# Performance work log

Measured on AMD Instinct MI355X. Metric: run time of the kernel, lower is better.

The kernel has to match this reference:

```python
"""Hybrid chunk-causal streaming-encoder trunk: DEPTH post-norm (DeepNorm) layers.

Each layer:
  h = x @ w_in  (one combined input projection whose columns are partitioned into
                 the MLA head group and the retention head group)
  a = MLA head group (8 heads, low-rank q / kv compression, decoupled rotary key,
      block-causal chunk mask, softmax over 128-query blocks)        -> (B,S,1024)
  r = retention head group (4 heads, multi-scale exponential decay,
      chunkwise-recurrent form, GroupNorm, swish gate)               -> (B,S,1024)
  x = LayerNorm(ALPHA * x + concat(a, r) @ w_out)
  x = LayerNorm(ALPHA * x + SwiGLU(x))

Inputs:  x (BATCH, SEQ, D_MODEL) float32, positions (BATCH, SEQ) int32,
         per-layer parameters stacked on a leading DEPTH axis.
Output:  (BATCH, SEQ, D_MODEL).
"""
import jax, jax.numpy as jnp
from jax import lax

D_MODEL = 2048
BATCH = 4
SEQ = 4096
DEPTH = 2

CHUNK = 64
Q_BLOCK = 128
MLA_HEADS = 8
MLA_Q_LORA = 512
MLA_KV_LORA = 256
MLA_NOPE_DIM = 128
MLA_ROPE_DIM = 64
MLA_V_DIM = 128
RET_HEADS = 4
RET_QK_DIM = 256
RET_V_DIM = 256
MIX_WIDTH = MLA_HEADS * MLA_V_DIM + RET_HEADS * RET_V_DIM
D_FF = -(-(8 * D_MODEL) // (3 * 256)) * 256
ROPE_THETA = 10000.0
LN_EPS = 1e-5
RMS_EPS = 1e-6
GN_EPS = 1e-5
ALPHA = (2 * DEPTH) ** 0.25
BETA = (8 * DEPTH) ** -0.25
IN_SIZES = (MLA_Q_LORA, MLA_KV_LORA, MLA_ROPE_DIM,
            RET_HEADS * RET_QK_DIM, RET_HEADS * RET_QK_DIM,
            RET_HEADS * RET_V_DIM, RET_HEADS * RET_V_DIM)
D_IN = sum(IN_SIZES)


def layer_norm(x, g, b):
    xf = x.astype(jnp.float32)
    mu = xf.mean(-1, keepdims=True)
    var = jnp.square(xf - mu).mean(-1, keepdims=True)
    return ((xf - mu) * lax.rsqrt(var + LN_EPS) * g + b).astype(x.dtype)


def rms_norm(x, g):
    xf = x.astype(jnp.float32)
    return (xf * lax.rsqrt(jnp.square(xf).mean(-1, keepdims=True) + RMS_EPS) * g).astype(x.dtype)


def rope_tables(positions, dim):
    inv_freq = ROPE_THETA ** (-jnp.arange(0, dim, 2, dtype=jnp.float32) / dim)
    ang = positions.astype(jnp.float32)[..., None] * inv_freq
    return jnp.cos(ang), jnp.sin(ang)


def apply_rope(t, cos, sin):
    tf = t.astype(jnp.float32)
    half = t.shape[-1] // 2
    t1, t2 = tf[..., :half], tf[..., half:]
    c, s = cos[:, :, None, :], sin[:, :, None, :]
    return jnp.concatenate([t1 * c - t2 * s, t2 * c + t1 * s], axis=-1).astype(t.dtype)


def split_columns(h):
    parts, start = [], 0
    for size in IN_SIZES:
        parts.append(h[..., start:start + size])
        start += size
    return parts


def mla_group(c_q, c_kv, k_rope, cos, sin, q_norm_g, kv_norm_g, w_uq, w_ukv):
    B, S, _ = c_q.shape
    H = MLA_HEADS
    q = (rms_norm(c_q, q_norm_g) @ w_uq).reshape(B, S, H, MLA_NOPE_DIM + MLA_ROPE_DIM)
    q_nope = q[..., :MLA_NOPE_DIM]
    q_rope = apply_rope(q[..., MLA_NOPE_DIM:], cos, sin)
    kv = (rms_norm(c_kv, kv_norm_g) @ w_ukv).reshape(B, S, H, MLA_NOPE_DIM + MLA_V_DIM)
    k_nope, v = kv[..., :MLA_NOPE_DIM], kv[..., MLA_NOPE_DIM:]
    k_r = apply_rope(k_rope[:, :, None, :], cos, sin)[:, :, 0, :]
    scale = (MLA_NOPE_DIM + MLA_ROPE_DIM) ** -0.5
    chunk_id = jnp.arange(S) // CHUNK
    neg = jnp.finfo(jnp.float32).min
    outs = []
    for blk in range(S // Q_BLOCK):
        q0 = blk * Q_BLOCK
        kend = q0 + Q_BLOCK
        s = (jnp.einsum('bqhd,bkhd->bhqk', q_nope[:, q0:kend], k_nope[:, :kend])
             + jnp.einsum('bqhr,bkr->bhqk', q_rope[:, q0:kend], k_r[:, :kend]))
        s = s.astype(jnp.float32) * scale
        mask = chunk_id[q0:kend, None] >= chunk_id[None, :kend]
        s = jnp.where(mask[None, None], s, neg)
        p = jax.nn.softmax(s, axis=-1).astype(v.dtype)
        outs.append(jnp.einsum('bhqk,bkhd->bqhd', p, v[:, :kend]))
    o = jnp.concatenate(outs, axis=1)
    return o.reshape(B, S, H * MLA_V_DIM)


def retention_group(rq, rk, rv, rg, cos, sin, gn_g, gn_b):
    B, S, _ = rq.shape
    H, DK, DV, L = RET_HEADS, RET_QK_DIM, RET_V_DIM, CHUNK
    NC = S // L
    f32 = jnp.float32
    q = apply_rope(rq.reshape(B, S, H, DK), cos, sin).astype(f32) * (DK ** -0.5)
    k = apply_rope(rk.reshape(B, S, H, DK), cos, sin).astype(f32)
    v = rv.reshape(B, S, H, DV).astype(f32)
    q = q.reshape(B, NC, L, H, DK)
    k = k.reshape(B, NC, L, H, DK)
    v = v.reshape(B, NC, L, H, DV)
    log_gamma = jnp.log1p(-jnp.exp2(-5.0 - jnp.arange(H, dtype=f32)))
    idx = jnp.arange(L, dtype=f32)
    intra_decay = jnp.exp(log_gamma[:, None, None] * jnp.abs(idx[:, None] - idx[None, :]))
    scores = jnp.einsum('bcnhd,bcmhd->bchnm', q, k) * intra_decay[None, None]
    o_intra = jnp.einsum('bchnm,bcmhe->bcnhe', scores, v)
    q_decay = jnp.exp(log_gamma[:, None] * (idx + 1.0))[None]
    k_decay = jnp.exp(log_gamma[:, None] * (L - 1.0 - idx))
    chunk_decay = jnp.exp(log_gamma * L)
    q_decay = q_decay[0]

    def step(state, inp):
        qc, kc, vc = inp
        o_inter = jnp.einsum('bnhd,hn,bhde->bnhe', qc, q_decay, state)
        state = (state * chunk_decay[None, :, None, None]
                 + jnp.einsum('bmhd,hm,bmhe->bhde', kc, k_decay, vc))
        return state, o_inter

    state0 = jnp.zeros((B, H, DK, DV), f32)
    xs = (q.transpose(1, 0, 2, 3, 4), k.transpose(1, 0, 2, 3, 4), v.transpose(1, 0, 2, 3, 4))
    _, o_inter = lax.scan(step, state0, xs)
    o = (o_intra + o_inter.transpose(1, 0, 2, 3, 4)).reshape(B, S, H, DV)
    mu = o.mean(-1, keepdims=True)
    var = jnp.square(o - mu).mean(-1, keepdims=True)
    o = ((o - mu) * lax.rsqrt(var + GN_EPS)).reshape(B, S, H * DV) * gn_g + gn_b
    o = jax.nn.silu(rg.astype(f32)) * o
    return o.astype(rq.dtype)


def setup_inputs(seed: int = 0) -> dict:
    key = jax.random.key(seed)
    ks = list(jax.random.split(key, 24))
    f32 = jnp.float32

    def nrm(k, shape, scale):
        return jax.random.normal(k, shape, f32) * scale

    x = jax.random.normal(ks[0], (BATCH, SEQ, D_MODEL), f32)
    start = jax.random.randint(ks[1], (BATCH, 1), 0, 4096, dtype=jnp.int32)
    positions = (start + jnp.arange(SEQ, dtype=jnp.int32)[None, :]).astype(jnp.int32)
    return {
        "x": x,
        "positions": positions,
        "ln_in_g": 1.0 + nrm(ks[2], (D_MODEL,), 0.02),
        "ln_in_b": nrm(ks[3], (D_MODEL,), 0.02),
        "w_in": nrm(ks[4], (DEPTH, D_MODEL, D_IN), D_MODEL ** -0.5),
        "q_norm_g": 1.0 + nrm(ks[5], (DEPTH, MLA_Q_LORA), 0.02),
        "kv_norm_g": 1.0 + nrm(ks[6], (DEPTH, MLA_KV_LORA), 0.02),
        "w_uq": nrm(ks[7], (DEPTH, MLA_Q_LORA, MLA_HEADS * (MLA_NOPE_DIM + MLA_ROPE_DIM)), MLA_Q_LORA ** -0.5),
        "w_ukv": nrm(ks[8], (DEPTH, MLA_KV_LORA, MLA_HEADS * (MLA_NOPE_DIM + MLA_V_DIM)), MLA_KV_LORA ** -0.5),
        "ret_gn_g": 1.0 + nrm(ks[9], (DEPTH, RET_HEADS * RET_V_DIM), 0.02),
        "ret_gn_b": nrm(ks[10], (DEPTH, RET_HEADS * RET_V_DIM), 0.02),
        "w_out": nrm(ks[11], (DEPTH, MIX_WIDTH, D_MODEL), (MIX_WIDTH ** -0.5) * BETA),
        "ln1_g": 1.0 + nrm(ks[12], (DEPTH, D_MODEL), 0.02),
        "ln1_b": nrm(ks[13], (DEPTH, D_MODEL), 0.02),
        "w_gate": nrm(ks[14], (DEPTH, D_MODEL, D_FF), D_MODEL ** -0.5),
        "w_up": nrm(ks[15], (DEPTH, D_MODEL, D_FF), D_MODEL ** -0.5),
        "w_down": nrm(ks[16], (DEPTH, D_FF, D_MODEL), (D_FF ** -0.5) * BETA),
        "ln2_g": 1.0 + nrm(ks[17], (DEPTH, D_MODEL), 0.02),
        "ln2_b": nrm(ks[18], (DEPTH, D_MODEL), 0.02),
    }


def reference(x, positions, ln_in_g, ln_in_b, w_in, q_norm_g, kv_norm_g, w_uq, w_ukv,
              ret_gn_g, ret_gn_b, w_out, ln1_g, ln1_b, w_gate, w_up, w_down, ln2_g, ln2_b):
    cos_m, sin_m = rope_tables(positions, MLA_ROPE_DIM)
    cos_r, sin_r = rope_tables(positions, RET_QK_DIM)
    x = layer_norm(x, ln_in_g, ln_in_b)
    for l in range(DEPTH):
        h = x @ w_in[l]
        c_q, c_kv, k_rope, rq, rk, rv, rg = split_columns(h)
        a = mla_group(c_q, c_kv, k_rope, cos_m, sin_m, q_norm_g[l], kv_norm_g[l], w_uq[l], w_ukv[l])
        r = retention_group(rq, rk, rv, rg, cos_r, sin_r, ret_gn_g[l], ret_gn_b[l])
        mix = jnp.concatenate([a, r], axis=-1) @ w_out[l]
        x = layer_norm(ALPHA * x + mix, ln1_g[l], ln1_b[l])
        f = (jax.nn.silu(x @ w_gate[l]) * (x @ w_up[l])) @ w_down[l]
        x = layer_norm(ALPHA * x + f, ln2_g[l], ln2_b[l])
    return x
```

## Files before the change

kernel.hip:

```cpp
#include <hip/hip_runtime.h>
#include <hip/hip_cooperative_groups.h>
#include <cstdio>
#include <cstdint>
namespace cg = cooperative_groups;

typedef float f32x16 __attribute__((ext_vector_type(16)));
typedef unsigned u32x2 __attribute__((ext_vector_type(2)));
typedef float f32x2_t __attribute__((ext_vector_type(2)));
typedef __bf16 bf16x2_t __attribute__((ext_vector_type(2)));
__device__ __forceinline__ unsigned pk2(float lo, float hi) { f32x2_t v = {lo, hi}; bf16x2_t b = __builtin_convertvector(v, bf16x2_t); return __builtin_bit_cast(unsigned, b); }
__device__ __forceinline__ float bf_lo(unsigned w) { return __uint_as_float(w << 16); }
__device__ __forceinline__ float bf_hi(unsigned w) { return __uint_as_float(w & 0xffff0000u); }

constexpr int TOK = 16384, SEQ = 4096, DM = 2048, DFF = 5632;
constexpr float ALPHA = 1.4142135623730951f;
constexpr float QSCALE = 0.10411754627697264f;
__device__ __forceinline__ float lg2gamma(int h) { return h == 0 ? -0.04580368961312479f : h == 1 ? -0.02272007650008353f : h == 2 ? -0.011315313227834146f : -0.005646563141142063f; }
__device__ __forceinline__ float shx(float v, int mask, int lane) { return __int_as_float(__builtin_amdgcn_ds_bpermute((lane ^ mask) << 2, __float_as_int(v))); }
namespace pg8 {
#define PG8_LAS __attribute__((address_space(3)))
typedef unsigned short bf16_t;
typedef short bf16x8 __attribute__((ext_vector_type(8)));
typedef float f32x4 __attribute__((ext_vector_type(4)));
typedef unsigned u32x4 __attribute__((ext_vector_type(4)));
// ... 340 lines not shown
#undef PG8_SA
#undef PG8_SB
#undef PG8_STAGE
#undef PG8_LDA
#undef PG8_LDB
#undef PG8_MMA
#undef PG8_WAIT_V
#undef PG8_WAIT_L
#undef PG8_BAR
#undef PG8_SCHED
}
}
#define PG8_SP2 true
#define PG8_ALIGN true

#define LAS __attribute__((address_space(3)))
using pg8::bf16_t; using pg8::bf16x8; using pg8::f32x4; using pg8::u32x4;
#define MFMA32(a, b, c) __builtin_amdgcn_mfma_f32_32x32x16_bf16((a), (b), (c), 0, 0, 0)
constexpr size_t MiB = 1u << 20;
constexpr size_t WS_SS = 0;
constexpr size_t WS_BAR = 512 * 1024;
constexpr size_t WS_WIN = 1 * MiB;
constexpr size_t WS_WUQ = 25 * MiB;
constexpr size_t WS_WKV = 26 * MiB + 512 * 1024;
constexpr size_t WS_WOUT = 28 * MiB;
constexpr size_t WS_TAB = 36 * MiB;
constexpr size_t WS_HN = 52 * MiB;
constexpr size_t WS_HT = 180 * MiB;
constexpr size_t WS_XB = 244 * MiB;
constexpr size_t WS_Q = 244 * MiB, WS_KR = 500 * MiB;
constexpr size_t WS_ST = 308 * MiB;
constexpr size_t WS_WGU = 308 * MiB, WS_WD = 352 * MiB;
constexpr size_t WS_KN = 436 * MiB;
constexpr size_t WS_VT = 468 * MiB;
constexpr size_t WS_ACT = 52 * MiB;
constexpr size_t WS_END = 502 * MiB;
constexpr int LDS_BYTES = 131072 + 1024;
constexpr int NPH = 17;

__device__ __forceinline__ float wave_sum(float v, int lane) {
#pragma unroll
    for (int o = 1; o < 64; o <<= 1) v += shx(v, o, lane);
    return v;
}
#define XB_TMO      128
#define XB_XCNT(j)  (256  + 64 * (j))
#define XB_XSUB(j)  (1280 + 64 * (j))
#define XB_XGEN(j)  (2304 + 64 * (j))
#define XB_TOP      3328
#define XB_TOPGEN   3392
#define XCD_BAR_WORDS 3456
#define XB_SPIN_CAP (1u << 18)

__device__ __forceinline__ unsigned xb_ld(unsigned* p)              { return __hip_atomic_load(p, __ATOMIC_RELAXED, __HIP_MEMORY_SCOPE_AGENT); }
__device__ __forceinline__ unsigned xb_add(unsigned* p, unsigned v) { return __hip_atomic_fetch_add(p, v, __ATOMIC_RELAXED, __HIP_MEMORY_SCOPE_AGENT); }
__device__ __forceinline__ unsigned xb_xcc_id() { return (unsigned)__builtin_amdgcn_s_getreg((3 << 11) | 20) & 0xFu; }
#define XB_SPIN(cond, bar) do { unsigned _sp = 0; while (cond) { __builtin_amdgcn_s_sleep(1); \
    if ((++_sp & 255u) == 0u) { if (xb_ld(&(bar)[XB_TMO])) break; if (_sp > XB_SPIN_CAP) { atomicAdd(&(bar)[XB_TMO], 1u); break; } } } } while (0)

struct XcdBarrier {
    unsigned* bar; unsigned x;
    volatile LAS unsigned* st;
};

__device__ __forceinline__ XcdBarrier xcd_barrier_post(unsigned* bar, volatile LAS unsigned* st) {
    XcdBarrier b; b.bar = bar; b.x = xb_xcc_id(); b.st = st;
    if (threadIdx.x == 0) (void)xb_add(&bar[XB_XCNT(b.x)], 1u);
    return b;
}
__device__ __forceinline__ void xcd_barrier_complete(unsigned* bar, unsigned x, unsigned& nloc, unsigned& nx) {
    const unsigned G = gridDim.x * gridDim.y * gridDim.z;
    unsigned sum, cnt, mine, sp = 0u;
    for (;;) {
        sum = 0u; cnt = 0u; mine = 0u;
#pragma unroll
        for (unsigned j = 0; j < 16; ++j) { const unsigned c = xb_ld(&bar[XB_XCNT(j)]); sum += c; cnt += (c > 0u) ? 1u : 0u; mine = (j == x) ? c : mine; }
        if (sum == G) break;
        __builtin_amdgcn_s_sleep(1);
        if ((++sp & 255u) == 0u) { if (xb_ld(&bar[XB_TMO])) break; if (sp > XB_SPIN_CAP) { atomicAdd(&bar[XB_TMO], 1u); break; } }
    }
    nloc = mine > 0u ? mine : 1u; nx = cnt > 0u ? cnt : 1u;
}

__device__ __forceinline__ void xcd_barrier(const XcdBarrier& b) {
    asm volatile("s_waitcnt vmcnt(0)" ::: "memory");
    __syncthreads();
    if (threadIdx.x == 0) {
        unsigned* bar = b.bar;
        __builtin_amdgcn_s_waitcnt(0);
        unsigned nloc = b.st[0], nx = b.st[1];
        if (nloc == 0u) { xcd_barrier_complete(bar, b.x, nloc, nx); b.st[0] = nloc; b.st[1] = nx; }
        const unsigned old = xb_add(&bar[XB_XSUB(b.x)], 1u);
        const unsigned gen = old / nloc;
        if (old + 1u == (gen + 1u) * nloc) {
            __builtin_amdgcn_fence(__ATOMIC_RELEASE, "agent");
            asm volatile("s_waitcnt vmcnt(0)" ::: "memory");
            const unsigned og = xb_add(&bar[XB_TOP], 1u);
            const unsigned tg = og / nx;
            if (og + 1u == (tg + 1u) * nx) xb_add(&bar[XB_TOPGEN], 1u);
            else XB_SPIN(xb_ld(&bar[XB_TOPGEN]) == tg, bar);
            __builtin_amdgcn_fence(__ATOMIC_ACQUIRE, "agent");
            xb_add(&bar[XB_XGEN(b.x)], 1u);
            asm volatile("s_waitcnt vmcnt(0)" ::: "memory");
        } else {
            XB_SPIN(xb_ld(&bar[XB_XGEN(b.x)]) == gen, bar);
            __builtin_amdgcn_fence(__ATOMIC_ACQUIRE, "agent");
            asm volatile("s_waitcnt vmcnt(0)" ::: "memory");
        }
    }
    __syncthreads();
}

template <int MODE> __device__ __forceinline__ void rowmap(int n, int& r1, int& r2) {
    r2 = -1;
    if (MODE == 0) {
        if (n < 800) r1 = n;
        else if (n < 832) r1 = n + 96;
        else if (n < 1856) r1 = 2048 + (n - 832);
        else if (n < 2880) { r1 = 3072 + (n - 1856); r2 = 4096 + (n - 1856); }
        else if (n < 3904) r1 = 5120 + (n - 2880);
        else r1 = 1024 + (n - 3904);
    } else if (MODE == 1) {
        const int h = n / 192, d = n % 192;
        if (d < 128) r1 = (h >> 1) * 256 + (h & 1) * 128 + d;
        else { const int i = d - 128; r1 = 1024 + (h >> 2) * 256 + (i >> 5) * 128 + (h & 3) * 32 + (i & 31); }
    } else if (MODE == 2) {
        const int h = n >> 8, d = n & 255;
        r1 = d < 128 ? h * 128 + d : 1024 + h * 128 + (d - 128);
    } else if (MODE == 3) r1 = n;
    else if (MODE == 4) r1 = 8 * (n >> 2) + (n & 3);
    else r1 = 8 * (n >> 2) + 4 + (n & 3);
}
template <int MODE> __device__ __forceinline__ void cvt_item(const float* __restrict__ W, int K, int N, const float* __restrict__ ksc, bf16_t* WT, LAS float* scr, int item, int lane) {
    const int nblk = N / 32, kb = item / nblk, nb = item % nblk, k0 = 64 * kb, n0 = 32 * nb;
#pragma unroll 8
    for (int i = 0; i < 32; ++i) { const int kk = 2 * i + (lane >> 5); float v = W[(size_t)(k0 + kk) * N + n0 + (lane & 31)]; if (ksc) v *= ksc[k0 + kk]; scr[kk * 33 + (lane & 31)] = v; }
    asm volatile("s_waitcnt lgkmcnt(0)" ::: "memory");
    const int c = lane & 7;
#pragma unroll
    for (int j = 0; j < 4; ++j) {
        const int n = (lane >> 3) + 8 * j; const LAS float* s = scr + (8 * c) * 33 + n;
        u32x4 o; o.x = pk2(s[0 * 33], s[1 * 33]); o.y = pk2(s[2 * 33], s[3 * 33]); o.z = pk2(s[4 * 33], s[5 * 33]); o.w = pk2(s[6 * 33], s[7 * 33]);
        int r1, r2; rowmap<MODE>(n0 + n, r1, r2);
        *(u32x4*)(WT + (size_t)r1 * K + k0 + 8 * c) = o;
        if (MODE == 0) { if (r2 >= 0) *(u32x4*)(WT + (size_t)r2 * K + k0 + 8 * c) = o; }
    }
    asm volatile("s_waitcnt lgkmcnt(0)" ::: "memory");
}
__device__ __forceinline__ void ln_row(const float* src, float* dstf, bf16_t* dstb, const float* __restrict__ g, const float* __restrict__ b, int lane) {
    f32x4 v[8]; float s = 0.f;
#pragma unroll
    for (int j = 0; j < 8; ++j) { v[j] = ((const f32x4*)src)[lane + 64 * j]; s += (v[j][0] + v[j][1]) + (v[j][2] + v[j][3]); }
    const float mean = wave_sum(s, lane) * (1.0f / 2048.0f); float s2 = 0.f;
#pragma unroll
    for (int j = 0; j < 8; ++j) { v[j] = v[j] - mean; s2 += pg8::dot4(v[j]); }
    const float rstd = rsqrtf(wave_sum(s2, lane) * (1.0f / 2048.0f) + 1e-5f);
#pragma unroll
    for (int j = 0; j < 8; ++j) {
        const f32x4 gg = ((const f32x4*)g)[lane + 64 * j], bb = ((const f32x4*)b)[lane + 64 * j];
        const f32x4 o = v[j] * rstd * gg + bb;
        ((f32x4*)dstf)[lane + 64 * j] = o;
        u32x2 w; w.x = pk2(o[0], o[1]); w.y = pk2(o[2], o[3]);
        ((u32x2*)dstb)[lane + 64 * j] = w;
    }
}
__device__ __forceinline__ int sig32(int r) { return (r & 0x13) | ((r & 4) << 1) | ((r & 8) >> 1); }
__device__ __forceinline__ bf16x8 pack_half(const f32x16& x, int s) {
    u32x4 p; p.x = pk2(x[8 * s + 0], x[8 * s + 1]); p.y = pk2(x[8 * s + 2], x[8 * s + 3]); p.z = pk2(x[8 * s + 4], x[8 * s + 5]); p.w = pk2(x[8 * s + 6], x[8 * s + 7]);
    return __builtin_bit_cast(bf16x8, p);
}
__device__ __forceinline__ f32x16 zero16() { f32x16 z;
#pragma unroll
    for (int i = 0; i < 16; ++i) z[i] = 0.f; return z; }

__device__ __forceinline__ bf16x8 ldf(const bf16_t* ub, unsigned off) { return *(const bf16x8*)((const char*)ub + off); }
__device__ __forceinline__ u32x2 ld8(const bf16_t* ub, unsigned off) { return *(const u32x2*)((const char*)ub + off); }
__device__ __forceinline__ void st8(bf16_t* ub, unsigned off, u32x2 v) { *(u32x2*)((char*)ub + off) = v; }

__device__ __forceinline__ void scan_wave(const bf16_t* __restrict__ hT, bf16_t* __restrict__ ST, int wt, int lane) {
    asm volatile("" : "+v"(lane));
    const int r32 = lane & 31, hi = lane >> 5;
    const int bh = wt >> 6, it = (wt >> 3) & 7, jt = wt & 7, h = bh & 3, b = bh >> 2;
    const bf16_t* kd = hT + (size_t)(h * 256 + 32 * it) * TOK + (size_t)b * SEQ;
    const bf16_t* vv = hT + (size_t)(1024 + h * 256 + 32 * jt) * TOK + (size_t)b * SEQ;
    const unsigned lo = (unsigned)(r32 * TOK + 8 * hi) * 2u;
    bf16_t* so = ST + ((size_t)(bh * 64) << 16) + (32 * jt) * 256 + 32 * it;
    const unsigned so_l = (unsigned)(r32 * 256 + 4 * hi) * 2u;
    const float g64 = __builtin_amdgcn_exp2f(64.0f * lg2gamma(h));
    f32x16 st = zero16();
#pragma unroll 2
    for (int c = 0; c < 64; ++c) {
#pragma unroll
        for (int a = 0; a < 4; ++a) { u32x2 w; w.x = pk2(st[4 * a], st[4 * a + 1]); w.y = pk2(st[4 * a + 2], st[4 * a + 3]); st8(so + ((size_t)c << 16) + 8 * a, so_l, w); }
        if (c < 63) {
            st = st * g64;
#pragma unroll
            for (int ks = 0; ks < 4; ++ks) {
                const bf16x8 af = ldf(kd + 64 * c + 16 * ks, lo), bfr = ldf(vv + 64 * c + 16 * ks, lo);
                st = MFMA32(af, bfr, st);
            }
        }
    }
}
__device__ __forceinline__ void retc_half(f32x16 (&acc)[4], int hf, bool has_state, const bf16_t* su, unsigned s_l, const bf16_t* hNu, unsigned q_l, float qd,
                                          const bf16_t* vu, unsigned v_l, const bf16x8 p0, const bf16x8 p1, const bf16x8 p2, const bf16x8 p3) {
#pragma unroll
    for (int e = 0; e < 4; ++e) acc[e] = zero16();
    if (has_state) {
#pragma unroll 2
        for (int ks = 0; ks < 16; ++ks) {
            const bf16x8 qf = ldf(hNu + 2048 + 16 * ks, q_l);
#pragma unroll
            for (int e = 0; e < 4; ++e) { const bf16x8 af = ldf(su + (4 * hf + e) * 8192 + 16 * ks, s_l); acc[e] = MFMA32(af, qf, acc[e]); }
            asm volatile("" ::: "memory");
        }
#pragma unroll
        for (int e = 0; e < 4; ++e) acc[e] = acc[e] * qd;
    }
#pragma unroll
    for (int e = 0; e < 4; ++e) {
        const bf16_t* ve = vu + (size_t)(4 * hf + e) * 32 * TOK;
        const bf16x8 v0 = ldf(ve, v_l), v1 = ldf(ve + 16, v_l), v2 = ldf(ve + 32, v_l), v3 = ldf(ve + 48, v_l);
        acc[e] = MFMA32(v0, p0, acc[e]); acc[e] = MFMA32(v1, p1, acc[e]); acc[e] = MFMA32(v2, p2, acc[e]); acc[e] = MFMA32(v3, p3, acc[e]);
        if (e & 1) asm volatile("" ::: "memory");
    }
}
__device__ __forceinline__ void retc_wave(bf16_t* hN, const bf16_t* __restrict__ hT, const bf16_t* __restrict__ ST, const float* __restrict__ gng, const float* __restrict__ gnb, int task, int lane) {
    asm volatile("" : "+v"(lane));
    const int r32 = lane & 31, hi = lane >> 5;
    const int half = task & 1, c = (task >> 1) & 63, bh = task >> 7, h = bh & 3, b = bh >> 2;
    const size_t tok0 = (size_t)b * SEQ + 64 * c;
    const int nl = 32 * half + r32;
    const float lg2 = lg2gamma(h);
    bf16_t* hNu = hN + tok0 * 4096 + h * 256;
    const unsigned q_l = (unsigned)(nl * 4096 + 8 * hi) * 2u;
    const unsigned k_l = (unsigned)(sig32(r32) * 4096 + 8 * hi) * 2u;
    const unsigned g_l = (unsigned)(nl * 4096 + 4 * hi) * 2u;
    bf16x8 p0, p1, p2, p3;
    {
        f32x16 s0 = zero16(), s1 = zero16();
#pragma unroll 2
        for (int ks = 0; ks < 16; ++ks) {
            const bf16x8 qf = ldf(hNu + 2048 + 16 * ks, q_l);
            const bf16x8 k0 = ldf(hNu + 3072 + 16 * ks, k_l), k1 = ldf(hNu + 3072 + 32 * 4096 + 16 * ks, k_l);
            s0 = MFMA32(k0, qf, s0); s1 = MFMA32(k1, qf, s1);
            if ((ks & 1) == 1) asm volatile("" ::: "memory");
        }
#pragma unroll
        for (int i = 0; i < 16; ++i) {
            const int m0 = 16 * (i >> 3) + 8 * hi + (i & 7);
            s0[i] *= __builtin_amdgcn_exp2f(lg2 * fabsf((float)(nl - m0)));
            s1[i] *= __builtin_amdgcn_exp2f(lg2 * fabsf((float)(nl - m0 - 32)));
        }
        p0 = pack_half(s0, 0); p1 = pack_half(s0, 1); p2 = pack_half(s1, 0); p3 = pack_half(s1, 1);
    }
    const bf16_t* su = ST + ((size_t)(bh * 64 + c) << 16);
    const unsigned s_l = (unsigned)(r32 * 256 + 8 * hi) * 2u;
    const float qd = __builtin_amdgcn_exp2f(lg2 * (float)(nl + 1));
    const bf16_t* vu = hT + (size_t)(1024 + h * 256) * TOK + tok0;
    const unsigned v_l = (unsigned)(r32 * TOK + 8 * hi) * 2u;
    float s = 0.f, q = 0.f;
    unsigned pa[32];
    {
        f32x16 acc[4];
        retc_half(acc, 0, c > 0, su, s_l, hNu, q_l, qd, vu, v_l, p0, p1, p2, p3);
#pragma unroll
        for (int e = 0; e < 4; ++e)
#pragma unroll
            for (int i = 0; i < 16; i += 2) { const float x0 = acc[e][i], x1 = acc[e][i + 1]; s += x0 + x1; q += x0 * x0 + x1 * x1; pa[8 * e + (i >> 1)] = pk2(x0, x1); }
    }
    f32x16 acc[4];
    retc_half(acc, 1, c > 0, su, s_l, hNu, q_l, qd, vu, v_l, p0, p1, p2, p3);
#pragma unroll
    for (int e = 0; e < 4; ++e)
#pragma unroll
        for (int i = 0; i < 16; ++i) { s += acc[e][i]; q += acc[e][i] * acc[e][i]; }
    s += shx(s, 32, lane); q += shx(q, 32, lane);
    const float mu = s * (1.0f / 256.0f);
    const float rstd = rsqrtf(fmaxf(q * (1.0f / 256.0f) - mu * mu, 0.f) + 1e-5f);
    const float* gg = gng + h * 256 + 4 * hi; const float* gb = gnb + h * 256 + 4 * hi;
#pragma unroll
    for (int e = 0; e < 8; ++e)
#pragma unroll
        for (int a = 0; a < 4; ++a) {
            const int e0 = 32 * e + 8 * a;
            const f32x4 g4 = *(const f32x4*)(gg + e0), b4 = *(const f32x4*)(gb + e0);
            const u32x2 rw = ld8(hNu + 1024 + e0, g_l);
            const float r0 = bf_lo(rw.x), r1 = bf_hi(rw.x), r2 = bf_lo(rw.y), r3 = bf_hi(rw.y);
            float x[4];
            if (e < 4) { const unsigned w0 = pa[8 * e + 2 * a], w1 = pa[8 * e + 2 * a + 1]; x[0] = bf_lo(w0); x[1] = bf_hi(w0); x[2] = bf_lo(w1); x[3] = bf_hi(w1); }
            else { x[0] = acc[e & 3][4 * a]; x[1] = acc[e & 3][4 * a + 1]; x[2] = acc[e & 3][4 * a + 2]; x[3] = acc[e & 3][4 * a + 3]; }
            float y[4];
#pragma unroll
            for (int j = 0; j < 4; ++j) y[j] = (x[j] - mu) * rstd * g4[j] + b4[j];
            y[0] *= r0 * __builtin_amdgcn_rcpf(1.0f + __builtin_amdgcn_exp2f(-1.4426950408889634f * r0));
            y[1] *= r1 * __builtin_amdgcn_rcpf(1.0f + __builtin_amdgcn_exp2f(-1.4426950408889634f * r1));
            y[2] *= r2 * __builtin_amdgcn_rcpf(1.0f + __builtin_amdgcn_exp2f(-1.4426950408889634f * r2));
            y[3] *= r3 * __builtin_amdgcn_rcpf(1.0f + __builtin_amdgcn_exp2f(-1.4426950408889634f * r3));
            u32x2 w; w.x = pk2(y[0], y[1]); w.y = pk2(y[2], y[3]);
            st8(hNu + 1024 + e0, g_l, w);
            if (a & 1) asm volatile("" ::: "memory");
        }
}
__device__ __forceinline__ void attn_wave(const bf16_t* __restrict__ Q, const bf16_t* __restrict__ Kn, const bf16_t* __restrict__ KR, const bf16_t* __restrict__ VT, bf16_t* O, int b, int h, int qg, int lane) {
    asm volatile("" : "+v"(lane));
    const int r32 = lane & 31, hi = lane >> 5;
    const size_t n0 = (size_t)b * SEQ + 32 * qg;
    bf16x8 qf[12];
    { const bf16_t* qu = Q + n0 * 1536 + h * 192; const unsigned q_l = (unsigned)(r32 * 1536 + 8 * hi) * 2u;
#pragma unroll
      for (int ks = 0; ks < 12; ++ks) qf[ks] = ldf(qu + 16 * ks, q_l); }
    f32x16 o[4];
#pragma unroll
    for (int d = 0; d < 4; ++d) o[d] = zero16();
    float mrun = -1e30f, l = 0.f;
    const int nt = (qg >> 1) + 1;
    const int sg = sig32(r32);
    const bf16_t* ku = Kn + (size_t)b * SEQ * 1024 + h * 128;
    const bf16_t* ru = KR + (size_t)b * SEQ * 64;
    const bf16_t* vu = VT + (size_t)h * 128 * TOK + (size_t)b * SEQ;
    const unsigned k_l = (unsigned)(sg * 1024 + 8 * hi) * 2u, r_l = (unsigned)(sg * 64 + 8 * hi) * 2u, v_l = (unsigned)(r32 * TOK + 8 * hi) * 2u;
    for (int kt = 0; kt < nt; ++kt) {
        f32x16 s0 = zero16(), s1 = zero16();
        const bf16_t* k0 = ku + (size_t)kt * 64 * 1024; const bf16_t* r0 = ru + (size_t)kt * 64 * 64;
#pragma unroll
        for (int ks = 0; ks < 8; ++ks) {
            const bf16x8 a0 = ldf(k0 + 16 * ks, k_l), a1 = ldf(k0 + 32 * 1024 + 16 * ks, k_l);
            s0 = MFMA32(a0, qf[ks], s0); s1 = MFMA32(a1, qf[ks], s1);
            if ((ks & 3) == 3) asm volatile("" ::: "memory");
        }
#pragma unroll
        for (int ks = 0; ks < 4; ++ks) {
            const bf16x8 a0 = ldf(r0 + 16 * ks, r_l), a1 = ldf(r0 + 32 * 64 + 16 * ks, r_l);
            s0 = MFMA32(a0, qf[8 + ks], s0); s1 = MFMA32(a1, qf[8 + ks], s1);
        }
        asm volatile("" ::: "memory");
        float mx = fmaxf(s0[0], s1[0]);
#pragma unroll
        for (int i = 1; i < 16; ++i) mx = fmaxf(mx, fmaxf(s0[i], s1[i]));
        mx = fmaxf(mx, shx(mx, 32, lane));
        const float mn = fmaxf(mrun, mx), al = __builtin_amdgcn_exp2f(mrun - mn); mrun = mn;
        float ps = 0.f;
#pragma unroll
        for (int i = 0; i < 16; ++i) { s0[i] = __builtin_amdgcn_exp2f(s0[i] - mn); s1[i] = __builtin_amdgcn_exp2f(s1[i] - mn); ps += s0[i] + s1[i]; }
        l = l * al + ps;
#pragma unroll
        for (int d = 0; d < 4; ++d) o[d] = o[d] * al;
        const bf16x8 p0 = pack_half(s0, 0), p1 = pack_half(s0, 1), p2 = pack_half(s1, 0), p3 = pack_half(s1, 1);
        const bf16_t* v0 = vu + kt * 64;
#pragma unroll
        for (int d = 0; d < 4; ++d) {
            const bf16_t* vd = v0 + (size_t)d * 32 * TOK;
            const bf16x8 f0 = ldf(vd, v_l), f1 = ldf(vd + 16, v_l), f2 = ldf(vd + 32, v_l), f3 = ldf(vd + 48, v_l);
            o[d] = MFMA32(f0, p0, o[d]); o[d] = MFMA32(f1, p1, o[d]); o[d] = MFMA32(f2, p2, o[d]); o[d] = MFMA32(f3, p3, o[d]);
            if (d & 1) asm volatile("" ::: "memory");
        }
    }
    l += shx(l, 32, lane);
    const float inv = 1.0f / l;
    bf16_t* ou = O + n0 * 4096 + h * 128; const unsigned o_l = (unsigned)(r32 * 4096 + 4 * hi) * 2u;
#pragma unroll
    for (int d = 0; d < 4; ++d)
#pragma unroll
        for (int a = 0; a < 4; ++a) {
            u32x2 w; w.x = pk2(o[d][4 * a] * inv, o[d][4 * a + 1] * inv); w.y = pk2(o[d][4 * a + 2] * inv, o[d][4 * a + 3] * inv);
            st8(ou + 32 * d + 8 * a, o_l, w);
        }
}
typedef __attribute__((address_space(4))) const char* kptr_t;
template <class T> __device__ __forceinline__ T* karg(kptr_t kp, int off) { typedef __attribute__((address_space(1))) T* Gp; return (T*)(*(const __attribute__((address_space(4))) Gp*)(kp + off)); }
struct Args { const float* in[19]; float* out; unsigned char* ws; int ph_lo, ph_hi; };

__global__ void __launch_bounds__(512, 2) mk_fwd(Args a) {
    extern __shared__ __attribute__((aligned(16))) unsigned char lds_raw[];
    LAS unsigned char* lds = (LAS unsigned char*)lds_raw;
    LAS unsigned char* lds_raw_las = lds;
    cg::this_grid().sync();
    if (threadIdx.x < 4) ((volatile LAS unsigned*)(lds_raw_las + 131072))[threadIdx.x] = 0u;
    __syncthreads();
    XcdBarrier bar = xcd_barrier_post((unsigned*)(a.ws + WS_BAR), (volatile LAS unsigned*)(lds_raw_las + 131072));
        const int G = gridDim.x, bx0 = blockIdx.x;
    const int NGW = G * 8;
    const int NTH = G * 512;
    const kptr_t kp0 = (kptr_t)__builtin_amdgcn_kernarg_segment_ptr();
#define KARG(T, off) (karg<T>(kp, (off)))
#define IN(i) KARG(const float, 8 * (i))
#define x_in IN(0)
#define positions ((const int*)IN(1))
#define xres KARG(float, 152)
#define ssb ((float*)(ws + WS_SS))
#define Win_t ((bf16_t*)(ws + WS_WIN))
#define Wuq_t ((bf16_t*)(ws + WS_WUQ))
#define Wkv_t ((bf16_t*)(ws + WS_WKV))
#define Wout_t ((bf16_t*)(ws + WS_WOUT))
#define Wgu_t ((bf16_t*)(ws + WS_WGU))
#define Wd_t ((bf16_t*)(ws + WS_WD))
#define cosT ((float*)(ws + WS_TAB))
#define sinT ((float*)(ws + WS_TAB) + (size_t)TOK * 128)
#define hN ((bf16_t*)(ws + WS_HN))
#define hT ((bf16_t*)(ws + WS_HT))
#define xb ((bf16_t*)(ws + WS_XB))
#define Qb ((bf16_t*)(ws + WS_Q))
#define KR ((bf16_t*)(ws + WS_KR))
#define ST ((bf16_t*)(ws + WS_ST))
#define Kn ((bf16_t*)(ws + WS_KN))
#define VT ((bf16_t*)(ws + WS_VT))
#define act ((bf16_t*)(ws + WS_ACT))
    int ph = 0;
#define PH_BEGIN if (a.ph_lo <= ph && ph < a.ph_hi) { kptr_t kp = kp0; asm volatile("" : "+s"(kp)); unsigned char* const ws = KARG(unsigned char, 160); int bx = bx0; asm volatile("" : "+s"(bx));
#define IDS int tid_ = threadIdx.x; asm volatile("" : "+v"(tid_)); const int lane = tid_ & 63; const int wave = __builtin_amdgcn_readfirstlane(tid_ >> 6); const int gw = wave * G + bx; LAS float* scr = (LAS float*)(lds + wave * 16384); const int gtid = bx * 512 + wave * 64 + lane; (void)scr; (void)gtid; (void)gw;
#define PH_END   if (ph + 1 < a.ph_hi) { XcdBarrier b2 = bar; asm volatile("" : "+s"(b2.bar)); xcd_barrier(b2); } } ++ph;

#define CVT_ATTN(l) do { \
        const float* w_in_l = IN(4) + (size_t)(l) * 2048 * 4928; const float* w_uq_l = IN(7) + (size_t)(l) * 512 * 1536; \
        const float* w_ukv_l = IN(8) + (size_t)(l) * 256 * 2048; const float* w_out_l = IN(11) + (size_t)(l) * 2048 * 2048; \
        const float* qng = IN(5) + (l) * 512; const float* kvng = IN(6) + (l) * 256; \
        for (int it = gw; it < 7616; it += NGW) { int r = it; \
            if (r < 4928) { cvt_item<0>(w_in_l, 2048, 4928, nullptr, Win_t, scr, r, lane); continue; } r -= 4928; \
            if (r < 384) { cvt_item<1>(w_uq_l, 512, 1536, qng, Wuq_t, scr, r, lane); continue; } r -= 384; \
            if (r < 256) { cvt_item<2>(w_ukv_l, 256, 2048, kvng, Wkv_t, scr, r, lane); continue; } r -= 256; \
            cvt_item<3>(w_out_l, 2048, 2048, nullptr, Wout_t, scr, r, lane); } \
        for (int i = gtid; i < 192 * 256; i += NTH) { const int rr = i >> 8, cc = i & 255; const int row = rr < 96 ? 800 + rr : 928 + (rr - 96); \
            unsigned z = 0u; asm volatile("" : "+v"(z)); *(u32x4*)(Win_t + (size_t)row * 2048 + cc * 8) = (u32x4){z, z, z, z}; } \
    } while (0)
#define CVT_FFN(l) do { \
        const float* w_g = IN(14) + (size_t)(l) * 2048 * 5632; const float* w_u = IN(15) + (size_t)(l) * 2048 * 5632; const float* w_d = IN(16) + (size_t)(l) * 5632 * 2048; \
        for (int it = gw; it < 3 * 5632; it += NGW) { int r = it; \
            if (r < 5632) { cvt_item<4>(w_g, 2048, 5632, nullptr, Wgu_t, scr, r, lane); continue; } r -= 5632; \
            if (r < 5632) { cvt_item<5>(w_u, 2048, 5632, nullptr, Wgu_t, scr, r, lane); continue; } r -= 5632; \
            cvt_item<3>(w_d, 5632, 2048, nullptr, Wd_t, scr, r, lane); } \
    } while (0)

    PH_BEGIN
        IDS
        for (int idx = gtid; idx < TOK * 128; idx += NTH) {
            const int t = idx >> 7, j = idx & 127;
            const float invf = __builtin_amdgcn_exp2f(-(float)j * (13.287712379549449f / 128.0f));
            const double rev = (double)positions[t] * (double)invf * 0.15915494309189535;
            const float fr = (float)(rev - __builtin_rint(rev));
            cosT[idx] = __builtin_amdgcn_cosf(fr); sinT[idx] = __builtin_amdgcn_sinf(fr);
        }
        for (int i = gtid; i < 4 * TOK; i += NTH) ssb[i] = 0.f;
#ifndef DIS_CVT
        CVT_ATTN(0);
#endif
#ifndef DIS_LN
        for (int m = gw; m < TOK; m += NGW) ln_row(x_in + (size_t)m * DM, xres + (size_t)m * DM, xb + (size_t)m * DM, IN(2), IN(3), lane);
#endif
    PH_END

    for (int l = 0; l < 2; ++l) {

        PH_BEGIN
            float* ssq = ssb + (size_t)l * 2 * TOK; float* sskv = ssq + TOK;
#ifndef DIS_G1
            { pg8::Gemm g{xb, Win_t, TOK, 4096, 2048, 2048, 2048}; pg8::StaticOrder S; S.init(TOK, 4096, G, bx);
              pg8::EpiIn E{hN, KR, ssq, sskv, cosT, sinT};
              pg8::gemm_phase<pg8::EpiIn, pg8::StaticOrder, PG8_ALIGN, PG8_SP2>(lds, g, S, E); }
#endif
#ifndef DIS_G2
            { pg8::Gemm g{Win_t + (size_t)4096 * 2048, xb, 2048, TOK, 2048, 2048, 2048}; pg8::StaticOrder S; S.init(2048, TOK, G, bx);
              pg8::EpiInT E{hT, cosT, sinT};
              pg8::gemm_phase<pg8::EpiInT, pg8::StaticOrder, PG8_ALIGN, PG8_SP2>(lds, g, S, E); }
#endif
        PH_END
        PH_BEGIN
            float* ssq = ssb + (size_t)l * 2 * TOK; float* sskv = ssq + TOK;
#ifndef DIS_G3
            { pg8::Gemm g{hN, Wuq_t, TOK, 1536, 512, 4096, 512}; pg8::StaticOrder S; S.init(TOK, 1536, G, bx);
              pg8::EpiQ E{Qb, ssq, cosT, sinT};
              pg8::gemm_phase<pg8::EpiQ, pg8::StaticOrder, PG8_ALIGN, PG8_SP2>(lds, g, S, E); }
#endif
#ifndef DIS_G4
            { pg8::Gemm g{hN + 512, Wkv_t, TOK, 1024, 256, 4096, 256}; pg8::StaticOrder S; S.init(TOK, 1024, G, bx);
              pg8::EpiK E{Kn, sskv};
              pg8::gemm_phase<pg8::EpiK, pg8::StaticOrder, PG8_ALIGN, PG8_SP2>(lds, g, S, E); }
#endif
#ifndef DIS_G5
            { pg8::Gemm g{Wkv_t + (size_t)1024 * 256, hN + 512, 1024, TOK, 256, 256, 4096}; pg8::StaticOrder S; S.init(1024, TOK, G, bx);
              pg8::EpiVT E{VT, sskv};
              pg8::gemm_phase<pg8::EpiVT, pg8::StaticOrder, PG8_ALIGN, PG8_SP2>(lds, g, S, E); }
#endif
#ifndef DIS_SCAN
            { IDS
            for (int wt = gw; wt < 1024; wt += NGW) scan_wave(hT, ST, wt, lane); }
#endif
        PH_END
        PH_BEGIN
            IDS
            for (int bt = bx; bt < 512; bt += G) {
                const int b2 = bt & 255, xcd = b2 & 7, y = b2 >> 3, bh = xcd * 4 + (y >> 3), q8 = y & 7;
                const int qb8 = bt < 256 ? q8 : 15 - q8;
#ifndef DIS_ATTN
                attn_wave(Qb, Kn, KR, VT, hN, bh >> 3, bh & 7, 8 * qb8 + wave, lane);
#endif
            }
#ifndef DIS_RETC
            for (int task = bx * 8 + wave; task < 2048; task += NGW) retc_wave(hN, hT, ST, IN(9) + l * 1024, IN(10) + l * 1024, task, lane);
#endif
        PH_END
        PH_BEGIN
#ifndef DIS_G6
            { pg8::Gemm g{hN, Wout_t, TOK, 2048, 2048, 4096, 2048}; pg8::StaticOrder S; S.init(TOK, 2048, G, bx);
              pg8::EpiRes E{xres};
              pg8::gemm_phase<pg8::EpiRes, pg8::StaticOrder, PG8_ALIGN, PG8_SP2>(lds, g, S, E); }
#endif
        PH_END
        PH_BEGIN
            IDS
#ifndef DIS_LN
            for (int m = gw; m < TOK; m += NGW) ln_row(xres + (size_t)m * DM, xres + (size_t)m * DM, xb + (size_t)m * DM, IN(12) + l * DM, IN(13) + l * DM, lane);
#endif
#ifndef DIS_CVT
            CVT_FFN(l);
#endif
        PH_END
        PH_BEGIN
#ifndef DIS_G7
            { pg8::Gemm g{xb, Wgu_t, TOK, 2 * DFF, 2048, 2048, 2048}; pg8::StaticOrder S; S.init(TOK, 2 * DFF, G, bx);
              pg8::EpiGU E{act};
              pg8::gemm_phase<pg8::EpiGU, pg8::StaticOrder, PG8_ALIGN, PG8_SP2>(lds, g, S, E); }
#endif
        PH_END
        PH_BEGIN
#ifndef DIS_G8
            { pg8::Gemm g{act, Wd_t, TOK, 2048, DFF, DFF, DFF}; pg8::StaticOrder S; S.init(TOK, 2048, G, bx);
              pg8::EpiRes E{xres};
              pg8::gemm_phase<pg8::EpiRes, pg8::StaticOrder, PG8_ALIGN, PG8_SP2>(lds, g, S, E); }
#endif
        PH_END
        PH_BEGIN
            IDS
#ifndef DIS_LN
            for (int m = gw; m < TOK; m += NGW) ln_row(xres + (size_t)m * DM, xres + (size_t)m * DM, xb + (size_t)m * DM, IN(17) + l * DM, IN(18) + l * DM, lane);
#endif
#ifndef DIS_CVT
            if (l == 0) CVT_ATTN(1);
#endif
        PH_END
    }
}

#undef IN
#undef KARG
#undef x_in
#undef positions
#undef xres
#undef ssb
#undef Win_t
#undef Wuq_t
#undef Wkv_t
#undef Wout_t
#undef Wgu_t
#undef Wd_t
#undef cosT
#undef sinT
#undef hN
#undef hT
#undef xb
#undef Qb
#undef KR
#undef ST
#undef Kn
#undef VT
#undef act
#ifndef MK_SPLIT
#define MK_SPLIT 0
#endif
extern "C" void kernel_launch(void* const* d_in, const int* in_sizes, int n_in, void* d_out, int out_size, void* d_ws, size_t ws_size, hipStream_t stream) {
    static int grid = 0;
    if (grid == 0) {
        if (n_in != 19 || out_size != TOK * DM || ws_size < WS_END) { fprintf(stderr, "kernel_launch: unexpected shapes (n_in %d, out %d, ws %zu)\n", n_in, out_size, ws_size); grid = -1; return; }
        int dev = 0, cus = 0, per_cu = 0;
        (void)hipGetDevice(&dev); (void)hipDeviceGetAttribute(&cus, hipDeviceAttributeMultiprocessorCount, dev);
        if (hipFuncSetAttribute((const void*)mk_fwd, hipFuncAttributeMaxDynamicSharedMemorySize, LDS_BYTES) != hipSuccess) { fprintf(stderr, "kernel_launch: hipFuncSetAttribute failed\n"); grid = -1; return; }
        if (hipOccupancyMaxActiveBlocksPerMultiprocessor(&per_cu, (const void*)mk_fwd, 512, LDS_BYTES) != hipSuccess || per_cu < 1) { fprintf(stderr, "kernel_launch: occupancy query says %d\n", per_cu); per_cu = 1; }
        (void)hipGetLastError();
        grid = cus * 1;
        if (grid <= 0) grid = 256;
    }
    if (grid < 0) return;
    if (hipMemsetAsync((char*)d_ws + WS_BAR, 0, XCD_BAR_WORDS * 4, stream) != hipSuccess) { fprintf(stderr, "kernel_launch: memset failed\n"); return; }
    Args a{};
    for (int i = 0; i < 19; ++i) a.in[i] = (const float*)d_in[i];
    a.out = (float*)d_out; a.ws = (unsigned char*)d_ws;
#if MK_SPLIT
    for (int p = 0; p < NPH; ++p) { a.ph_lo = p; a.ph_hi = p + 1; void* args[] = {&a};
        hipError_t e = hipLaunchCooperativeKernel((const void*)mk_fwd, dim3(grid), dim3(512), args, LDS_BYTES, stream);
        if (e != hipSuccess) { fprintf(stderr, "launch %d failed: %s\n", p, hipGetErrorString(e)); break; } }
#else
    a.ph_lo = 0; a.ph_hi = NPH; void* args[] = {&a};
    hipError_t e = hipLaunchCooperativeKernel((const void*)mk_fwd, dim3(grid), dim3(512), args, LDS_BYTES, stream);
    if (e != hipSuccess) fprintf(stderr, "cooperative launch failed: %s (grid %d)\n", hipGetErrorString(e), grid);
#endif
}
```

Baseline: 5.516 ms.

## Share K/V tiles across waves via double-buffered LDS in MLA attention

```diff
diff --git a/kernel.hip b/kernel.hip
--- a/kernel.hip
+++ b/kernel.hip
@@ -666,60 +666,79 @@
             if (a & 1) asm volatile("" ::: "memory");
         }
 }
-__device__ __forceinline__ void attn_wave(const bf16_t* __restrict__ Q, const bf16_t* __restrict__ Kn, const bf16_t* __restrict__ KR, const bf16_t* __restrict__ VT, bf16_t* O, int b, int h, int qg, int lane) {
-    asm volatile("" : "+v"(lane));
-    const int r32 = lane & 31, hi = lane >> 5;
+constexpr int ATT_KBYTES = 64 * 384, ATT_VBYTES = 128 * 128, ATT_BUF = ATT_KBYTES + ATT_VBYTES;
+__device__ __forceinline__ void attn_unit(LAS unsigned char* lds, const bf16_t* __restrict__ Q, const bf16_t* __restrict__ Kn, const bf16_t* __restrict__ KR, const bf16_t* __restrict__ VT, bf16_t* O, int b, int h, int qb8) {
+    int tid = threadIdx.x; asm volatile("" : "+v"(tid));
+    const int lane = tid & 63, wave = __builtin_amdgcn_readfirstlane(tid >> 6), r32 = lane & 31, hi = lane >> 5;
+    const int qg = 8 * qb8 + wave;
     const size_t n0 = (size_t)b * SEQ + 32 * qg;
     bf16x8 qf[12];
     { const bf16_t* qu = Q + n0 * 1536 + h * 192; const unsigned q_l = (unsigned)(r32 * 1536 + 8 * hi) * 2u;
 #pragma unroll
       for (int ks = 0; ks < 12; ++ks) qf[ks] = ldf(qu + 16 * ks, q_l); }
-    f32x16 o[4];
-#pragma unroll
-    for (int d = 0; d < 4; ++d) o[d] = zero16();
-    float mrun = -1e30f, l = 0.f;
-    const int nt = (qg >> 1) + 1;
-    const int sg = sig32(r32);
+    const int kr0 = tid >> 4, kc0 = tid & 15, rr = tid >> 3, rc = tid & 7;
+    const unsigned kst = (unsigned)(kr0 * 384 + (((kc0 & 8) | ((kc0 ^ (kr0 >> 1)) & 7)) << 4));
+    const unsigned rst = (unsigned)(rr * 384 + ((16 | ((rc ^ (rr >> 1)) & 7)) << 4));
+    const unsigned vst = (unsigned)(ATT_KBYTES + rr * 128 + (((rc ^ (rr >> 1)) & 7) << 4));
+    const unsigned gk = (unsigned)(kr0 * 1024 + kc0 * 8) * 2u, gr = (unsigned)(rr * 64 + rc * 8) * 2u, gv = (unsigned)(rr * TOK + rc * 8) * 2u;
     const bf16_t* ku = Kn + (size_t)b * SEQ * 1024 + h * 128;
     const bf16_t* ru = KR + (size_t)b * SEQ * 64;
     const bf16_t* vu = VT + (size_t)h * 128 * TOK + (size_t)b * SEQ;
-    const unsigned k_l = (unsigned)(sg * 1024 + 8 * hi) * 2u, r_l = (unsigned)(sg * 64 + 8 * hi) * 2u, v_l = (unsigned)(r32 * TOK + 8 * hi) * 2u;
-    for (int kt = 0; kt < nt; ++kt) {
-        f32x16 s0 = zero16(), s1 = zero16();
-        const bf16_t* k0 = ku + (size_t)kt * 64 * 1024; const bf16_t* r0 = ru + (size_t)kt * 64 * 64;
-#pragma unroll
-        for (int ks = 0; ks < 8; ++ks) {
-            const bf16x8 a0 = ldf(k0 + 16 * ks, k_l), a1 = ldf(k0 + 32 * 1024 + 16 * ks, k_l);
-            s0 = MFMA32(a0, qf[ks], s0); s1 = MFMA32(a1, qf[ks], s1);
-            if ((ks & 3) == 3) asm volatile("" ::: "memory");
-        }
-#pragma unroll
-        for (int ks = 0; ks < 4; ++ks) {
-            const bf16x8 a0 = ldf(r0 + 16 * ks, r_l), a1 = ldf(r0 + 32 * 64 + 16 * ks, r_l);
-            s0 = MFMA32(a0, qf[8 + ks], s0); s1 = MFMA32(a1, qf[8 + ks], s1);
-        }
-        asm volatile("" ::: "memory");
-        float mx = fmaxf(s0[0], s1[0]);
-#pragma unroll
-        for (int i = 1; i < 16; ++i) mx = fmaxf(mx, fmaxf(s0[i], s1[i]));
-        mx = fmaxf(mx, shx(mx, 32, lane));
-        const float mn = fmaxf(mrun, mx), al = __builtin_amdgcn_exp2f(mrun - mn); mrun = mn;
-        float ps = 0.f;
-#pragma unroll
-        for (int i = 0; i < 16; ++i) { s0[i] = __builtin_amdgcn_exp2f(s0[i] - mn); s1[i] = __builtin_amdgcn_exp2f(s1[i] - mn); ps += s0[i] + s1[i]; }
-        l = l * al + ps;
-#pragma unroll
-        for (int d = 0; d < 4; ++d) o[d] = o[d] * al;
-        const bf16x8 p0 = pack_half(s0, 0), p1 = pack_half(s0, 1), p2 = pack_half(s1, 0), p3 = pack_half(s1, 1);
-        const bf16_t* v0 = vu + kt * 64;
-#pragma unroll
-        for (int d = 0; d < 4; ++d) {
-            const bf16_t* vd = v0 + (size_t)d * 32 * TOK;
-            const bf16x8 f0 = ldf(vd, v_l), f1 = ldf(vd + 16, v_l), f2 = ldf(vd + 32, v_l), f3 = ldf(vd + 48, v_l);
-            o[d] = MFMA32(f0, p0, o[d]); o[d] = MFMA32(f1, p1, o[d]); o[d] = MFMA32(f2, p2, o[d]); o[d] = MFMA32(f3, p3, o[d]);
-            if (d & 1) asm volatile("" ::: "memory");
-        }
-    }
+    const int sg = sig32(r32), sk = (sg >> 1) & 7, sv = (r32 >> 1) & 7;
+    unsigned koff[4], voff[4];
+#pragma unroll
+    for (int k2 = 0; k2 < 4; ++k2) {
+        koff[k2] = (unsigned)(sg * 384 + ((((2 * k2) ^ (sk & 6)) | (hi ^ (sk & 1))) << 4));
+        voff[k2] = (unsigned)(ATT_KBYTES + r32 * 128 + ((((2 * k2) ^ (sv & 6)) | (hi ^ (sv & 1))) << 4));
+    }
+    f32x16 o[4];
+#pragma unroll
+    for (int d = 0; d < 4; ++d) o[d] = zero16();
+    float mrun = -1e30f, l = 0.f;
+    const int nt_blk = 4 * qb8 + 4, nt_w = (qg >> 1) + 1;
+    bf16x8 g0, g1, g2, g3, g4;
+#define ATT_GLOAD(kt) do { const bf16_t* k0_ = ku + (size_t)(kt) * 64 * 1024; g0 = ldf(k0_, gk); g1 = ldf(k0_ + 32 * 1024, gk); g2 = ldf(ru + (size_t)(kt) * 64 * 64, gr); \
+        const bf16_t* v0_ = vu + (kt) * 64; g3 = ldf(v0_, gv); g4 = ldf(v0_ + (size_t)64 * TOK, gv); } while (0)
+#define ATT_LWRITE(bufo) do { LAS unsigned char* p_ = lds + (bufo); *(LAS bf16x8*)(p_ + kst) = g0; *(LAS bf16x8*)(p_ + kst + 32 * 384) = g1; *(LAS bf16x8*)(p_ + rst) = g2; \
+        *(LAS bf16x8*)(p_ + vst) = g3; *(LAS bf16x8*)(p_ + vst + 64 * 128) = g4; } while (0)
+    ATT_GLOAD(0);
+    ATT_LWRITE(0);
+    __syncthreads();
+    for (int kt = 0; kt < nt_blk; ++kt) {
+        const bool more = kt + 1 < nt_blk;
+        if (more) ATT_GLOAD(kt + 1);
+        if (kt < nt_w) {
+            const LAS unsigned char* bp = lds + (kt & 1) * ATT_BUF;
+            f32x16 s0 = zero16(), s1 = zero16();
+#pragma unroll
+            for (int ks = 0; ks < 12; ++ks) {
+                const bf16x8 a0 = *(const LAS bf16x8*)(bp + koff[ks & 3] + (ks >> 2) * 128), a1 = *(const LAS bf16x8*)(bp + koff[ks & 3] + (ks >> 2) * 128 + 32 * 384);
+                s0 = MFMA32(a0, qf[ks], s0); s1 = MFMA32(a1, qf[ks], s1);
+            }
+            float mx = fmaxf(s0[0], s1[0]);
+#pragma unroll
+            for (int i = 1; i < 16; ++i) mx = fmaxf(mx, fmaxf(s0[i], s1[i]));
+            mx = fmaxf(mx, shx(mx, 32, lane));
+            const float mn = fmaxf(mrun, mx), al = __builtin_amdgcn_exp2f(mrun - mn); mrun = mn;
+            float ps = 0.f;
+#pragma unroll
+            for (int i = 0; i < 16; ++i) { s0[i] = __builtin_amdgcn_exp2f(s0[i] - mn); s1[i] = __builtin_amdgcn_exp2f(s1[i] - mn); ps += s0[i] + s1[i]; }
+            l = l * al + ps;
+#pragma unroll
+            for (int d = 0; d < 4; ++d) o[d] = o[d] * al;
+            const bf16x8 p0 = pack_half(s0, 0), p1 = pack_half(s0, 1), p2 = pack_half(s1, 0), p3 = pack_half(s1, 1);
+#pragma unroll
+            for (int d = 0; d < 4; ++d) {
+                const bf16x8 f0 = *(const LAS bf16x8*)(bp + voff[0] + d * 4096), f1 = *(const LAS bf16x8*)(bp + voff[1] + d * 4096),
+                             f2 = *(const LAS bf16x8*)(bp + voff[2] + d * 4096), f3 = *(const LAS bf16x8*)(bp + voff[3] + d * 4096);
+                o[d] = MFMA32(f0, p0, o[d]); o[d] = MFMA32(f1, p1, o[d]); o[d] = MFMA32(f2, p2, o[d]); o[d] = MFMA32(f3, p3, o[d]);
+            }
+        }
+        if (more) ATT_LWRITE(((kt + 1) & 1) * ATT_BUF);
+        __syncthreads();
+    }
+#undef ATT_GLOAD
+#undef ATT_LWRITE
     l += shx(l, 32, lane);
     const float inv = 1.0f / l;
     bf16_t* ou = O + n0 * 4096 + h * 128; const unsigned o_l = (unsigned)(r32 * 4096 + 4 * hi) * 2u;
@@ -856,7 +875,7 @@
                 const int b2 = bt & 255, xcd = b2 & 7, y = b2 >> 3, bh = xcd * 4 + (y >> 3), q8 = y & 7;
                 const int qb8 = bt < 256 ? q8 : 15 - q8;
 #ifndef DIS_ATTN
-                attn_wave(Qb, Kn, KR, VT, hN, bh >> 3, bh & 7, 8 * qb8 + wave, lane);
+                attn_unit(lds, Qb, Kn, KR, VT, hN, bh >> 3, bh & 7, qb8);
 #endif
             }
 #ifndef DIS_RETC
```

Result: faster. 4.658 ms (-15.6%).
